# Performance work log

Hardware: AMD Instinct MI355X
Metric: run time of the kernel (lower is better)

## Reference

```python
"""One layer of a hybrid autoregressive decoder trunk with a Griffin-style gated parallel merge.

x: (BATCH, SEQ, D_MODEL) float32 residual stream -> returns (BATCH, SEQ, D_MODEL).

Per layer:
  n = RMSNorm(h)
  ONE combined input projection n @ w_in, columns partitioned into
    [short-conv B | C | h] [NSA q] [k_cmp v_cmp] [k_sel v_sel] [k_win v_win] [NSA branch gates] [merge gate conv | merge gate attn]
  mixer A: y_a = W_conv_out( B * causal_depthwise_conv3( C * h ) )
  mixer B: native sparse attention (NoPE), GQA 16 q heads / 4 kv heads, three branches
           (compressed blocks, gathered top-k selected blocks, sliding window), each with its own K/V,
           combined per head by sigmoid gates, then W_attn_out
  merged: h = h + W_o( sigmoid(g_a) * y_a + sigmoid(g_b) * y_b )
  h = h + SwiGLU(RMSNorm(h))
Final RMSNorm.
"""
import jax, jax.numpy as jnp
from jax import lax
import numpy as np

D_MODEL = 1024
BATCH = 4
SEQ = 4096
DEPTH = 1

CONV_DIM = 512
CONV_WIDTH = 3
N_HEADS = 16
N_KV_HEADS = 4
HEAD_DIM = 64
GROUP = N_HEADS // N_KV_HEADS
CMP_LEN = 32
CMP_STRIDE = 16
CMP_HIDDEN = 256
SEL_LEN = 64
SEL_TOP = 16
WINDOW = 512
Q_BLOCK = 64
N_NSA_BRANCHES = 3
D_FF = -(-8 * D_MODEL // (3 * 256)) * 256
EPS = 1e-6

Q_COLS = N_HEADS * HEAD_DIM
KV_COLS = N_KV_HEADS * HEAD_DIM
IN_SIZES = (CONV_DIM, CONV_DIM, CONV_DIM, Q_COLS,
            KV_COLS, KV_COLS, KV_COLS, KV_COLS, KV_COLS, KV_COLS,
            N_NSA_BRANCHES * N_HEADS, D_MODEL, D_MODEL)
IN_COLS = sum(IN_SIZES)


def _split_points():
    pts, acc = [], 0
    for s in IN_SIZES[:-1]:
        acc += s
        pts.append(acc)
    return pts


def rmsnorm(x, g):
    xf = x.astype(jnp.float32)
    y = xf * lax.rsqrt(jnp.mean(xf * xf, axis=-1, keepdims=True) + EPS)
    return (y * g.astype(jnp.float32)).astype(x.dtype)


def masked_softmax(s, mask):
    s = jnp.where(mask, s.astype(jnp.float32), -jnp.inf)
    m = jnp.max(s, axis=-1, keepdims=True)
    m = jnp.where(jnp.isfinite(m), m, 0.0)
    e = jnp.exp(s - m)
    return e / jnp.maximum(jnp.sum(e, axis=-1, keepdims=True), 1e-30)


def short_conv_mixer(b_gate, c_gate, h_in, conv_w, w_out):
    S = h_in.shape[1]
    u = c_gate * h_in
    up = jnp.pad(u, ((0, 0), (CONV_WIDTH - 1, 0), (0, 0)))
    conv = sum(up[:, k:k + S, :] * conv_w[k] for k in range(CONV_WIDTH))
    return (b_gate * conv) @ w_out


def compress(kv, pos, w1, w2, n_cmp):
    B = kv.shape[0]
    idx = jnp.arange(n_cmp)[:, None] * CMP_STRIDE + jnp.arange(CMP_LEN)[None, :]
    blk = kv[:, idx] + pos[None, None, :, None, :]
    blk = blk.transpose(0, 3, 1, 2, 4).reshape(B, N_KV_HEADS, n_cmp, CMP_LEN * HEAD_DIM)
    return jax.nn.gelu(blk @ w1) @ w2


def overlap_matrix(n_cmp, n_sel):
    cs = np.arange(n_cmp)[:, None] * CMP_STRIDE
    ss = np.arange(n_sel)[None, :] * SEL_LEN
    ov = np.maximum(0, np.minimum(cs + CMP_LEN, ss + SEL_LEN) - np.maximum(cs, ss))
    return jnp.asarray(ov / CMP_LEN, dtype=jnp.float32)


def nsa_attention(q, k_cmp, v_cmp, k_sel, v_sel, k_win, v_win, overlap, n_top):
    B, _, _, S, _ = q.shape
    n_cmp = k_cmp.shape[2]
    n_sel = k_sel.shape[2]
    scale = HEAD_DIM ** -0.5
    cmp_end = jnp.arange(n_cmp) * CMP_STRIDE + CMP_LEN - 1
    blk_ids = jnp.arange(n_sel)
    bi = jnp.arange(B)[:, None, None]
    hi = jnp.arange(N_KV_HEADS)[None, :, None]

    def block(b):
        q0 = b * Q_BLOCK
        qb = lax.dynamic_slice_in_dim(q, q0, Q_BLOCK, axis=3)
        t = q0 + jnp.arange(Q_BLOCK)
        s = jnp.einsum('bhgqd,bhnd->bhgqn', qb, k_cmp) * scale
        p_cmp = masked_softmax(s, cmp_end[None, :] <= t[:, None])
        o_cmp = jnp.einsum('bhgqn,bhnd->bhgqd', p_cmp.astype(v_cmp.dtype), v_cmp)
        imp = jnp.einsum('bhgqn,nm->bhqm', p_cmp, overlap)
        cur = t // SEL_LEN
        forced = (blk_ids[None, :] == 0) | (blk_ids[None, :] == cur[:, None]) | (blk_ids[None, :] == cur[:, None] - 1)
        imp = jnp.where(forced, jnp.inf, imp)
        imp = jnp.where(blk_ids[None, :] * SEL_LEN <= t[:, None], imp, -jnp.inf)
        top_val, top_idx = lax.top_k(imp, n_top)
        blk_ok = top_val > -jnp.inf
        flat = top_idx.reshape(B, N_KV_HEADS, Q_BLOCK * n_top)
        ks = k_sel[bi, hi, flat].reshape(B, N_KV_HEADS, Q_BLOCK, n_top * SEL_LEN, HEAD_DIM)
        vs = v_sel[bi, hi, flat].reshape(B, N_KV_HEADS, Q_BLOCK, n_top * SEL_LEN, HEAD_DIM)
        kpos = top_idx[..., None] * SEL_LEN + jnp.arange(SEL_LEN)
        smask = (kpos <= t[None, None, :, None, None]) & blk_ok[..., None]
        smask = smask.reshape(B, N_KV_HEADS, Q_BLOCK, n_top * SEL_LEN)
        s = jnp.einsum('bhgqd,bhqkd->bhgqk', qb, ks) * scale
        p = masked_softmax(s, smask[:, :, None])
        o_sel = jnp.einsum('bhgqk,bhqkd->bhgqd', p.astype(vs.dtype), vs)
        kw = lax.dynamic_slice_in_dim(k_win, q0, Q_BLOCK + WINDOW, axis=2)
        vw = lax.dynamic_slice_in_dim(v_win, q0, Q_BLOCK + WINDOW, axis=2)
        wpos = q0 - WINDOW + jnp.arange(Q_BLOCK + WINDOW)
        diff = t[:, None] - wpos[None, :]
        wmask = (diff >= 0) & (diff < WINDOW) & (wpos[None, :] >= 0)
        s = jnp.einsum('bhgqd,bhkd->bhgqk', qb, kw) * scale
        p = masked_softmax(s, wmask)
        o_win = jnp.einsum('bhgqk,bhkd->bhgqd', p.astype(vw.dtype), vw)
        return jnp.stack([o_cmp, o_sel, o_win], axis=0)

    out = lax.map(block, jnp.arange(S // Q_BLOCK))
    out = out.transpose(1, 2, 0, 5, 3, 4, 6)
    return out.reshape(N_NSA_BRANCHES, B, S, N_HEADS, HEAD_DIM)


def setup_inputs(seed: int = 0) -> dict:
    key = jax.random.key(seed)
    ks = jax.random.split(key, 20)
    L = DEPTH
    nrm = lambda k, shape, fan_in: jax.random.normal(k, shape, jnp.float32) * (fan_in ** -0.5)
    gain = lambda k, shape: 1.0 + 0.05 * jax.random.normal(k, shape, jnp.float32)
    return {
        "x": jax.random.normal(ks[0], (BATCH, SEQ, D_MODEL), jnp.float32),
        "w_in": nrm(ks[1], (L, D_MODEL, IN_COLS), D_MODEL),
        "conv_w": nrm(ks[2], (L, CONV_WIDTH, CONV_DIM), CONV_WIDTH),
        "w_conv_out": nrm(ks[3], (L, CONV_DIM, D_MODEL), CONV_DIM),
        "cmp_pos_k": 0.1 * jax.random.normal(ks[4], (L, CMP_LEN, HEAD_DIM), jnp.float32),
        "cmp_w1_k": nrm(ks[5], (L, CMP_LEN * HEAD_DIM, CMP_HIDDEN), CMP_LEN * HEAD_DIM),
        "cmp_w2_k": nrm(ks[6], (L, CMP_HIDDEN, HEAD_DIM), CMP_HIDDEN),
        "cmp_pos_v": 0.1 * jax.random.normal(ks[7], (L, CMP_LEN, HEAD_DIM), jnp.float32),
        "cmp_w1_v": nrm(ks[8], (L, CMP_LEN * HEAD_DIM, CMP_HIDDEN), CMP_LEN * HEAD_DIM),
        "cmp_w2_v": nrm(ks[9], (L, CMP_HIDDEN, HEAD_DIM), CMP_HIDDEN),
        "w_attn_out": nrm(ks[10], (L, Q_COLS, D_MODEL), Q_COLS),
        "w_o": nrm(ks[11], (L, D_MODEL, D_MODEL), D_MODEL),
        "g_mix": gain(ks[12], (L, D_MODEL)),
        "g_ffn": gain(ks[13], (L, D_MODEL)),
        "w_gate": nrm(ks[14], (L, D_MODEL, D_FF), D_MODEL),
        "w_up": nrm(ks[15], (L, D_MODEL, D_FF), D_MODEL),
        "w_down": nrm(ks[16], (L, D_FF, D_MODEL), D_FF),
        "g_final": gain(ks[17], (D_MODEL,)),
    }


def reference(x, w_in, conv_w, w_conv_out, cmp_pos_k, cmp_w1_k, cmp_w2_k, cmp_pos_v, cmp_w1_v, cmp_w2_v,
              w_attn_out, w_o, g_mix, g_ffn, w_gate, w_up, w_down, g_final):
    B, S, _ = x.shape
    n_cmp = (S - CMP_LEN) // CMP_STRIDE + 1
    n_sel = S // SEL_LEN
    n_top = min(SEL_TOP, n_sel)
    overlap = overlap_matrix(n_cmp, n_sel)
    split_pts = _split_points()
    h = x
    for l in range(DEPTH):
        n = rmsnorm(h, g_mix[l])
        proj = n @ w_in[l]
        (b_gate, c_gate, h_conv, q, k_c, v_c, k_s, v_s, k_w, v_w,
         g_br, g_conv, g_attn) = jnp.split(proj, split_pts, axis=-1)
        y_conv = short_conv_mixer(b_gate, c_gate, h_conv, conv_w[l], w_conv_out[l])
        q = q.reshape(B, S, N_KV_HEADS, GROUP, HEAD_DIM).transpose(0, 2, 3, 1, 4)
        kvh = lambda t: t.reshape(B, S, N_KV_HEADS, HEAD_DIM)
        k_cmp = compress(kvh(k_c), cmp_pos_k[l], cmp_w1_k[l], cmp_w2_k[l], n_cmp)
        v_cmp = compress(kvh(v_c), cmp_pos_v[l], cmp_w1_v[l], cmp_w2_v[l], n_cmp)
        selb = lambda t: kvh(t).reshape(B, n_sel, SEL_LEN, N_KV_HEADS, HEAD_DIM).transpose(0, 3, 1, 2, 4)
        winp = lambda t: jnp.pad(kvh(t).transpose(0, 2, 1, 3), ((0, 0), (0, 0), (WINDOW, 0), (0, 0)))
        o_all = nsa_attention(q, k_cmp, v_cmp, selb(k_s), selb(v_s), winp(k_w), winp(v_w), overlap, n_top)
        br_gates = jax.nn.sigmoid(g_br).reshape(B, S, N_NSA_BRANCHES, N_HEADS)
        o = jnp.einsum('bsch,cbshd->bshd', br_gates, o_all).reshape(B, S, Q_COLS)
        y_attn = o @ w_attn_out[l]
        mix = jax.nn.sigmoid(g_conv) * y_conv + jax.nn.sigmoid(g_attn) * y_attn
        h = h + mix @ w_o[l]
        n = rmsnorm(h, g_ffn[l])
        h = h + (jax.nn.silu(n @ w_gate[l]) * (n @ w_up[l])) @ w_down[l]
    return rmsnorm(h, g_final)
```

## Files before the change

kernel.hip:

```cpp
#include <hip/hip_runtime.h>
#include <hip/hip_cooperative_groups.h>
#include <cstdio>
#include <cstdint>
namespace cg = cooperative_groups;

#define LAS __attribute__((address_space(3)))
typedef unsigned short bf16_t;
typedef short bf16x8 __attribute__((ext_vector_type(8)));
typedef short s16x4 __attribute__((ext_vector_type(4)));
typedef float f32x4 __attribute__((ext_vector_type(4)));
typedef float f32x16 __attribute__((ext_vector_type(16)));
typedef unsigned u32x4 __attribute__((ext_vector_type(4)));
typedef unsigned u32x2 __attribute__((ext_vector_type(2)));
typedef float f32x2_t __attribute__((ext_vector_type(2)));
typedef __bf16 bf16x2_t __attribute__((ext_vector_type(2)));

constexpr int MTOK = 16384, DM = 1024, SEQ = 4096, NB = 4;
constexpr int PP = 6400;
constexpr int INCOLS = 6192;
constexpr int C_B = 0, C_C = 512, C_H = 1024, C_Q = 1536, C_KC = 2560, C_VC = 2816, C_KS = 3072, C_VS = 3328, C_KW = 3584, C_VW = 3840,
              C_GBR = 4096, C_GCONV = 4144, C_GATTN = 5168;
constexpr int DFF = 2816;
constexpr float EPS = 1e-6f;
constexpr float LOG2E = 1.4426950408889634f;
constexpr float QSCALE = 0.125f * LOG2E;

constexpr size_t MiB = 1u << 20;
constexpr size_t WS_PART1 = 0;
constexpr size_t WS_PART2 = 1 * MiB;
constexpr size_t WS_BIAS = 2 * MiB;
constexpr size_t WS_BAR = 2 * MiB + 65536;
constexpr size_t WS_WIN = 3 * MiB;
constexpr size_t WS_WCONV = 16 * MiB;
constexpr size_t WS_WATTN = 17 * MiB;
constexpr size_t WS_WO = 19 * MiB;
constexpr size_t WS_WUP = 21 * MiB;
constexpr size_t WS_WDOWN = 32 * MiB;
constexpr size_t WS_W1 = 38 * MiB;
constexpr size_t WS_W2 = 40 * MiB;
constexpr size_t WS_HID = 41 * MiB;
constexpr size_t WS_KCMP = 45 * MiB;
constexpr size_t WS_PROJ = 46 * MiB;
constexpr size_t WS_H1F = 46 * MiB;
constexpr size_t WS_H1B = 110 * MiB;
constexpr size_t WS_ACT = 142 * MiB;
constexpr size_t WS_NEED = 246 * MiB;
constexpr size_t OUT_BC = 32 * MiB;

constexpr int LDS_BYTES = 147456;

__device__ __forceinline__ float bf2f(unsigned short v) { return __uint_as_float(((unsigned)v) << 16); }
__device__ __forceinline__ unsigned pk2(float lo, float hi) { f32x2_t v = {lo, hi}; bf16x2_t b = __builtin_convertvector(v, bf16x2_t); return __builtin_bit_cast(unsigned, b); }
__device__ __forceinline__ float ex2(float x) { return __builtin_amdgcn_exp2f(x); }
__device__ __forceinline__ float sigmoidf_(float x) { return __builtin_amdgcn_rcpf(1.0f + ex2(-x * LOG2E)); }
__device__ __forceinline__ float lo_bf(unsigned w) { return __uint_as_float(w << 16); }
__device__ __forceinline__ float hi_bf(unsigned w) { return __uint_as_float(w & 0xffff0000u); }

namespace pg8 {
constexpr int BM = 256, BK = 64, HALF = 128, HTB = HALF * BK * 2, STAGE_BYTES = 8 * HTB, NXCD = 8, WGM = 8;
__host__ __device__ __forceinline__ int lds_byte(int r, int c) { const int st = (r >> 4) * 2 + (c >> 5), rr = r & 15, cc = c & 31, ob = rr * 64 + cc * 2; return st * 1024 + (ob ^ (((ob >> 9) & 1) << 5)); }
__host__ __device__ __forceinline__ void stage_rc(int b, int& R, int& C) { const int st = b / 1024, sb = b % 1024, swz = sb ^ (((sb >> 9) & 1) << 5); R = (st >> 1) * 16 + swz / 64; C = (st & 1) * 32 + (swz % 64) / 2; }
__host__ __device__ __forceinline__ int perm32(int rho) { const int n = rho >> 4, i = rho & 15; return 8 * (i >> 2) + 4 * n + (i & 3); }

struct Unit { int pm, pn; };
struct Gemm { const bf16_t* A; const bf16_t* Bt; int M, N, K; int lda; int a_kstep; int amode; };

struct StaticOrder {
    int nM, nN, nwg, G, c;
    __host__ __device__ void init(int M, int N, int G_, int c_) { nM = M / BM; nN = N / BM; nwg = nM * nN; G = G_; c = c_; }
    __host__ __device__ bool next(int i, Unit& u) const {
        const long L = (long)i * G + c; if (L >= nwg) return false;
        int wgid = (int)L; { const int q = nwg / NXCD, r = nwg % NXCD, xcd = wgid % NXCD, off = wgid / NXCD; wgid = (xcd < r ? xcd * (q + 1) : r * (q + 1) + (xcd - r) * q) + off; }
        const int nig = WGM * nN, gid = wgid / nig, fm = gid * WGM, gsz = (nM - fm) < WGM ? (nM - fm) : WGM;
        u.pm = fm + ((wgid % nig) % gsz); u.pn = (wgid % nig) / gsz; return true;
    }
};

__device__ __forceinline__ const char* a_tile(const Gemm& g, const Unit& u) {
    if (g.amode == 1) return (const char*)g.A + ((size_t)(u.pm >> 2) * SEQ * PP + (size_t)u.pn * 256 + (size_t)(u.pm & 3) * 64) * 2;
    if (g.amode == 2) return (const char*)g.A + ((size_t)u.pn * 4096 * 256 + (size_t)u.pm * 256 * 256) * 2;
    return (const char*)g.A + (size_t)u.pm * 256 * (size_t)g.lda * 2;
}

template <class Epi>
__device__ __forceinline__ void gemm_phase(LAS unsigned char* lds, const Gemm g, const StaticOrder& S, const Epi& E) {
#ifdef NO_GEMM
    return;
#endif
    int tid_ = threadIdx.x; asm volatile("" : "+v"(tid_));
    const int tid = tid_, wid = __builtin_amdgcn_readfirstlane(tid >> 6), lane = tid & 63, wr = wid >> 2, wc = wid & 3, fr = lane & 15, fq = lane >> 4;
    const int K = g.K, nt = K / BK;
    unsigned voffA[2], voffB[2];
#pragma unroll
    for (int i = 0; i < 2; ++i) { int R, C; stage_rc(tid * 16 + i * 8192, R, C); const int Rb = (R & ~31) + perm32(R & 31);
        voffA[i] = (unsigned)(R * g.lda + C) * 2u; voffB[i] = (unsigned)(Rb * K + C) * 2u; }
    const size_t kstepA = (size_t)g.a_kstep, kstepB = (size_t)(BK * 2);
    const size_t hstepA = (size_t)HALF * g.lda * 2, hstepB = (size_t)HALF * K * 2;
    const size_t tstepB = 2 * hstepB;
    const unsigned ldsw = (unsigned)wid * 1024u;
    const int aoff = lds_byte(wr * 64 + fr, fq * 8), boff = lds_byte(wc * 32 + fr, fq * 8);
#define PG8_SA(b, h) (((b) * 2 + (h)) * HTB)
#define PG8_SB(b, h) ((4 + (b) * 2 + (h)) * HTB)
#define PG8_STAGE(bufoff, gbase, voff) do { _Pragma("unroll") for (int _i = 0; _i < 2; ++_i) \
        __builtin_amdgcn_global_load_lds((const unsigned*)((const char*)(gbase) + (voff)[_i]), (LAS unsigned*)(lds + (bufoff) + ldsw + _i * 8192), 16, 0, 0); } while (0)
#define PG8_LDA(dst, b, h) do { _Pragma("unroll") for (int m = 0; m < 4; ++m) _Pragma("unroll") for (int k = 0; k < 2; ++k) dst[m][k] = *(const LAS bf16x8*)(lds + PG8_SA(b, h) + aoff + m * 2048 + k * 1024); } while (0)
#define PG8_LDB(dst, b, h) do { _Pragma("unroll") for (int n = 0; n < 2; ++n) _Pragma("unroll") for (int k = 0; k < 2; ++k) dst[n][k] = *(const LAS bf16x8*)(lds + PG8_SB(b, h) + boff + n * 2048 + k * 1024); } while (0)
#define PG8_MMA(ai, bj, At, Bt) do { __builtin_amdgcn_s_setprio(1); _Pragma("unroll") for (int m = 0; m < 4; ++m) _Pragma("unroll") for (int n = 0; n < 2; ++n) _Pragma("unroll") for (int k = 0; k < 2; ++k) \
        acc[ai][bj][m][n] = __builtin_amdgcn_mfma_f32_16x16x32_bf16(Bt[n][k], At[m][k], acc[ai][bj][m][n], 0, 0, 0); __builtin_amdgcn_s_setprio(0); } while (0)
#define PG8_WAIT_V(n) asm volatile("s_waitcnt vmcnt(" #n ")" ::: "memory")
#define PG8_WAIT_L(n) asm volatile("s_waitcnt lgkmcnt(" #n ")" ::: "memory")
#define PG8_BAR __builtin_amdgcn_s_barrier()
#define PG8_SCHED __builtin_amdgcn_sched_barrier(0)
    Unit cur, nxt; int ui = 0;
    if (!S.next(0, cur)) return;
    f32x4 acc[2][2][4][2];
#pragma unroll
    for (int a = 0; a < 2; ++a)
#pragma unroll
        for (int b = 0; b < 2; ++b)
#pragma unroll
            for (int m = 0; m < 4; ++m)
#pragma unroll
                for (int n = 0; n < 2; ++n) acc[a][b][m][n] = (f32x4){0.f, 0.f, 0.f, 0.f};
    bf16x8 At[4][2], B0[2][2], B1[2][2];
    const char* cA = a_tile(g, cur); const char* cB = (const char*)g.Bt + (size_t)cur.pn * tstepB;
    PG8_STAGE(PG8_SB(0, 0), cB, voffB); PG8_STAGE(PG8_SB(0, 1), cB + hstepB, voffB); PG8_STAGE(PG8_SA(0, 0), cA, voffA); PG8_STAGE(PG8_SA(0, 1), cA + hstepA, voffA);
    if (wr == 1) PG8_BAR;
    PG8_WAIT_V(2); PG8_BAR;
    PG8_STAGE(PG8_SB(1, 0), cB + kstepB, voffB); PG8_STAGE(PG8_SA(1, 0), cA + kstepA, voffA); PG8_STAGE(PG8_SB(1, 1), cB + hstepB + kstepB, voffB);
    PG8_WAIT_V(6); PG8_BAR;
    for (;;) {
        const bool has_next = S.next(ui + 1, nxt);
        const char* nA = has_next ? a_tile(g, nxt) : cA; const char* nB = has_next ? (const char*)g.Bt + (size_t)nxt.pn * tstepB : cB;
        for (int t = 0; t < nt; t += 2) {
            const bool last = (t == nt - 2);
            const char* a1 = cA + (size_t)(t + 1) * kstepA;
            const char* a2 = last ? nA : cA + (size_t)(t + 2) * kstepA; const char* b2 = last ? nB : cB + (size_t)(t + 2) * kstepB;
            const char* a3 = a2 + kstepA; const char* b3 = b2 + kstepB;
            PG8_LDB(B0, 0, 0); PG8_LDB(B1, 0, 1); PG8_SCHED; PG8_LDA(At, 0, 0); PG8_STAGE(PG8_SA(1, 1), a1 + hstepA, voffA);
            PG8_WAIT_V(8); PG8_WAIT_L(0); PG8_BAR; PG8_MMA(0, 0, At, B0); PG8_MMA(0, 1, At, B1); PG8_BAR; PG8_SCHED;
            PG8_LDA(At, 0, 1); PG8_STAGE(PG8_SB(0, 0), b2, voffB); PG8_STAGE(PG8_SB(0, 1), b2 + hstepB, voffB); PG8_STAGE(PG8_SA(0, 0), a2, voffA);
            PG8_WAIT_V(8); PG8_WAIT_L(0); PG8_BAR; PG8_MMA(1, 0, At, B0); PG8_MMA(1, 1, At, B1); PG8_BAR; PG8_SCHED;
            PG8_LDB(B0, 1, 0); PG8_LDB(B1, 1, 1); PG8_SCHED; PG8_LDA(At, 1, 0); PG8_STAGE(PG8_SA(0, 1), a2 + hstepA, voffA);
            PG8_WAIT_V(8); PG8_WAIT_L(0); PG8_BAR; PG8_MMA(0, 0, At, B0); PG8_MMA(0, 1, At, B1); PG8_BAR; PG8_SCHED;
            PG8_LDA(At, 1, 1); PG8_STAGE(PG8_SB(1, 0), b3, voffB); PG8_STAGE(PG8_SB(1, 1), b3 + hstepB, voffB); PG8_STAGE(PG8_SA(1, 0), a3, voffA);
            PG8_WAIT_V(8); PG8_WAIT_L(0); PG8_BAR; PG8_MMA(1, 0, At, B0); PG8_MMA(1, 1, At, B1); PG8_BAR; PG8_SCHED;
        }
        if (wr == 0) PG8_BAR;
        E(acc, cur, wr, wc, fr, fq);
        if (!has_next) break;
#pragma unroll
        for (int a = 0; a < 2; ++a)
#pragma unroll
            for (int b = 0; b < 2; ++b)
#pragma unroll
                for (int m = 0; m < 4; ++m)
#pragma unroll
                    for (int n = 0; n < 2; ++n) acc[a][b][m][n] = (f32x4){0.f, 0.f, 0.f, 0.f};
        cur = nxt; cA = nA; cB = nB; ++ui;
        if (wr == 1) PG8_BAR;
    }
    PG8_WAIT_V(0);
    PG8_BAR;
#undef PG8_SA
#undef PG8_SB
#undef PG8_STAGE
#undef PG8_LDA
#undef PG8_LDB
#undef PG8_MMA
#undef PG8_WAIT_V
#undef PG8_WAIT_L
#undef PG8_BAR
#undef PG8_SCHED
}

typedef f32x4 Acc[2][2][4][2];
#define EPI_LOOP_BEGIN \
    _Pragma("unroll") for (int ai = 0; ai < 2; ++ai) _Pragma("unroll") for (int m = 0; m < 4; ++m) { const int row = u.pm * BM + wr * 64 + fr + ai * HALF + m * 16; \
    _Pragma("unroll") for (int bj = 0; bj < 2; ++bj) { const f32x4 v0 = acc[ai][bj][m][0], v1 = acc[ai][bj][m][1]; const int col = u.pn * BM + bj * HALF + wc * 32 + 8 * fq;
#define EPI_LOOP_END } }
__device__ __forceinline__ u32x4 pack8(const f32x4 a, const f32x4 b) { u32x4 w; w.x = pk2(a[0], a[1]); w.y = pk2(a[2], a[3]); w.z = pk2(b[0], b[1]); w.w = pk2(b[2], b[3]); return w; }

struct EpiProj { bf16_t* O; int ldc;
    __device__ __forceinline__ void operator()(const Acc& acc, const Unit& u, int wr, int wc, int fr, int fq) const {
        EPI_LOOP_BEGIN
            *(u32x4*)(O + (size_t)row * ldc + col) = pack8(v0, v1);
        EPI_LOOP_END
    } };
__device__ __forceinline__ float gelu_tanh(float x) {
    const float z = x * (1.0f + 0.044715f * x * x) * (2.0f * 0.7978845608028654f * LOG2E);
    return x * __builtin_amdgcn_rcpf(1.0f + ex2(-z));
}
struct EpiHid { bf16_t* O; const float* bias;
    __device__ __forceinline__ void operator()(const Acc& acc, const Unit& u, int wr, int wc, int fr, int fq) const {
        EPI_LOOP_BEGIN
            const int c = col - u.pn * BM; const float* bp = bias + u.pn * 256 + c;
            const f32x4 b0 = *(const f32x4*)bp, b1 = *(const f32x4*)(bp + 4);
            f32x4 a = v0 + b0, b = v1 + b1;
#pragma unroll
            for (int j = 0; j < 4; ++j) { a[j] = gelu_tanh(a[j]); b[j] = gelu_tanh(b[j]); }
            *(u32x4*)(O + (size_t)u.pn * 4096 * 256 + (size_t)row * 256 + c) = pack8(a, b);
        EPI_LOOP_END
    } };
struct EpiCmp { bf16_t* O;
    __device__ __forceinline__ void operator()(const Acc& acc, const Unit& u, int wr, int wc, int fr, int fq) const {
        EPI_LOOP_BEGIN
            const int c = col - u.pn * BM;
            if (c < 64) { u32x4 w = pack8(v0, v1); if ((row & 255) == 255) w = (u32x4){0u, 0u, 0u, 0u};
                *(u32x4*)(O + (size_t)u.pn * 4096 * 64 + (size_t)row * 64 + c) = w; }
        EPI_LOOP_END
    } };
template <int ADD> struct EpiMix { bf16_t* mix; const bf16_t* proj; int gcol;
    __device__ __forceinline__ void operator()(const Acc& acc, const Unit& u, int wr, int wc, int fr, int fq) const {
        EPI_LOOP_BEGIN
            const u32x4 gv = *(const u32x4*)(proj + (size_t)row * PP + gcol + col);
            f32x4 a, b;
            a[0] = sigmoidf_(lo_bf(gv.x)) * v0[0]; a[1] = sigmoidf_(hi_bf(gv.x)) * v0[1]; a[2] = sigmoidf_(lo_bf(gv.y)) * v0[2]; a[3] = sigmoidf_(hi_bf(gv.y)) * v0[3];
            b[0] = sigmoidf_(lo_bf(gv.z)) * v1[0]; b[1] = sigmoidf_(hi_bf(gv.z)) * v1[1]; b[2] = sigmoidf_(lo_bf(gv.w)) * v1[2]; b[3] = sigmoidf_(hi_bf(gv.w)) * v1[3];
            bf16_t* mp = mix + (size_t)row * DM + col;
            if (ADD) { const u32x4 pv = *(const u32x4*)mp;
                a[0] += lo_bf(pv.x); a[1] += hi_bf(pv.x); a[2] += lo_bf(pv.y); a[3] += hi_bf(pv.y); b[0] += lo_bf(pv.z); b[1] += hi_bf(pv.z); b[2] += lo_bf(pv.w); b[3] += hi_bf(pv.w); }
            *(u32x4*)mp = pack8(a, b);
        EPI_LOOP_END
    } };
template <int WB> struct EpiRes { const float* base; float* hf; bf16_t* hb; float* part;
    __device__ __forceinline__ void operator()(const Acc& acc, const Unit& u, int wr, int wc, int fr, int fq) const {
#pragma unroll
        for (int ai = 0; ai < 2; ++ai)
#pragma unroll
            for (int m = 0; m < 4; ++m) { const int row = u.pm * BM + wr * 64 + fr + ai * HALF + m * 16; float ss = 0.f;
#pragma unroll
                for (int bj = 0; bj < 2; ++bj) { const int col = u.pn * BM + bj * HALF + wc * 32 + 8 * fq; const size_t off = (size_t)row * DM + col;
                    const f32x4 x0 = *(const f32x4*)(base + off), x1 = *(const f32x4*)(base + off + 4);
                    const f32x4 a = x0 + acc[ai][bj][m][0], b = x1 + acc[ai][bj][m][1];
                    *(f32x4*)(hf + off) = a; *(f32x4*)(hf + off + 4) = b;
                    if (WB) *(u32x4*)(hb + off) = pack8(a, b);
                    ss += (a[0] * a[0] + a[1] * a[1]) + (a[2] * a[2] + a[3] * a[3]) + (b[0] * b[0] + b[1] * b[1]) + (b[2] * b[2] + b[3] * b[3]); }
                ss += __shfl_xor(ss, 16); ss += __shfl_xor(ss, 32);
                if (fq == 0) part[(size_t)row * 16 + u.pn * 4 + wc] = ss; }
    } };
struct EpiUp { bf16_t* act; const float* part;
    __device__ __forceinline__ void operator()(const Acc& acc, const Unit& u, int wr, int wc, int fr, int fq) const {
#pragma unroll
        for (int ai = 0; ai < 2; ++ai)
#pragma unroll
            for (int m = 0; m < 4; ++m) { const int row = u.pm * BM + wr * 64 + fr + ai * HALF + m * 16;
                const f32x4 pp = *(const f32x4*)(part + (size_t)row * 16 + 4 * fq); float ss = (pp[0] + pp[1]) + (pp[2] + pp[3]);
                ss += __shfl_xor(ss, 16); ss += __shfl_xor(ss, 32);
                const float r = __builtin_amdgcn_rsqf(ss * (1.0f / DM) + EPS);
                f32x4 a, b;
#pragma unroll
                for (int j = 0; j < 4; ++j) { const float g0 = acc[ai][0][m][0][j] * r, u0 = acc[ai][1][m][0][j] * r, g1 = acc[ai][0][m][1][j] * r, u1 = acc[ai][1][m][1][j] * r;
                    a[j] = g0 * sigmoidf_(g0) * u0; b[j] = g1 * sigmoidf_(g1) * u1; }
                *(u32x4*)(act + (size_t)row * DFF + u.pn * 128 + wc * 32 + 8 * fq) = pack8(a, b); }
    } };
}

namespace att {
constexpr int KB0 = 0, VB0 = 16384, IMP = 32768, IMPW = 65, SELM = IMP + 4 * 64 * IMPW * 4, WMASK = SELM + 512, WSF = WMASK + 64, STEPS = WSF + 8 * 32 * 4, QFR = STEPS + 8 * 128, ATT_LDS = QFR + 8 * 4096;
static_assert(ATT_LDS <= 143360, "attention LDS");
#define MFMA32(a, b, c) __builtin_amdgcn_mfma_f32_32x32x16_bf16((a), (b), (c), 0, 0, 0)
__device__ __forceinline__ int crow(int r, int hi) { return (r & 3) + 8 * (r >> 2) + 4 * hi; }
typedef short v4i16_t __attribute__((ext_vector_type(4)));
__device__ __forceinline__ s16x4 vtr(LAS const unsigned char* p) { return __builtin_bit_cast(s16x4, __builtin_amdgcn_ds_read_tr16_b64_v4i16((LAS v4i16_t*)p)); }

struct St { float m, l; f32x16 o0, o1; };

__device__ __forceinline__ void qk_tile(f32x16& p0, f32x16& p1, LAS const unsigned char* kb, LAS const unsigned char* qf, int r, int h) {
    bf16x8 k0[4], k1[4], qv[4];
#pragma unroll
    for (int d0 = 0; d0 < 4; ++d0) { k0[d0] = *(const LAS bf16x8*)(kb + (2 * d0 + h) * 1024 + r * 16); k1[d0] = *(const LAS bf16x8*)(kb + (2 * d0 + h) * 1024 + 512 + r * 16);
        qv[d0] = *(const LAS bf16x8*)(qf + d0 * 1024); }
#pragma unroll
    for (int i = 0; i < 16; ++i) { p0[i] = 0.f; p1[i] = 0.f; }
    __builtin_amdgcn_sched_barrier(0);
#pragma unroll
    for (int d0 = 0; d0 < 4; ++d0) { p0 = MFMA32(k0[d0], qv[d0], p0); p1 = MFMA32(k1[d0], qv[d0], p1); }
}
__device__ __forceinline__ void apply_mask(f32x16& p0, f32x16& p1, unsigned long long allow, int h) {
    if (__all(allow == ~0ull)) return;
    const unsigned long long a = allow >> (4 * h); const unsigned lo = (unsigned)a, hi = (unsigned)(a >> 32);
#pragma unroll
    for (int i = 0; i < 16; ++i) { const int cb = (i & 3) + 8 * (i >> 2);
        p0[i] = ((lo >> cb) & 1u) ? p0[i] : -INFINITY; p1[i] = ((hi >> cb) & 1u) ? p1[i] : -INFINITY; }
}
__device__ __forceinline__ float rowmax32(const f32x16& p0, const f32x16& p1) {
    float a = fmaxf(p0[0], p1[0]);
#pragma unroll
    for (int i = 1; i < 16; ++i) a = fmaxf(a, fmaxf(p0[i], p1[i]));
    return fmaxf(a, __shfl_xor(a, 32));
}
__device__ __forceinline__ void pv_tile(f32x16& o0, f32x16& o1, LAS const unsigned char* vb, const f32x16& p0, const f32x16& p1, int lane, int h) {
    bf16x8 pa[4];
#pragma unroll
    for (int s = 0; s < 4; ++s) { u32x4 w;
#pragma unroll
        for (int j = 0; j < 4; ++j) { const int i0 = 8 * (s & 1) + 2 * j; w[j] = (s < 2) ? pk2(p0[i0], p0[i0 + 1]) : pk2(p1[i0], p1[i0 + 1]); }
        pa[s] = __builtin_bit_cast(bf16x8, w); }
    LAS const unsigned char* vp = vb + ((lane >> 4) & 1) * 32 + (lane & 3) * 8 + (4 * h + ((lane & 15) >> 2)) * 64;
    s16x4 l0[4], h0[4], l1[4], h1[4];
#pragma unroll
    for (int s = 0; s < 4; ++s) { l0[s] = vtr(vp + s * 1024); h0[s] = vtr(vp + s * 1024 + 512); l1[s] = vtr(vp + 4096 + s * 1024); h1[s] = vtr(vp + 4096 + s * 1024 + 512); }
    __builtin_amdgcn_sched_barrier(0);
#pragma unroll
    for (int s = 0; s < 4; ++s) {
        const bf16x8 v0 = (bf16x8){l0[s][0], l0[s][1], l0[s][2], l0[s][3], h0[s][0], h0[s][1], h0[s][2], h0[s][3]};
        const bf16x8 v1 = (bf16x8){l1[s][0], l1[s][1], l1[s][2], l1[s][3], h1[s][0], h1[s][1], h1[s][2], h1[s][3]};
        o0 = MFMA32(pa[s], v0, o0); o1 = MFMA32(pa[s], v1, o1);
    }
}
__device__ __forceinline__ void tile_online(St& st, LAS const unsigned char* kb, LAS const unsigned char* vb, LAS const unsigned char* qr, unsigned long long allow,
                                            LAS float* wsf, int lane, int r, int h) {
    f32x16 p0, p1; qk_tile(p0, p1, kb, qr, r, h); __builtin_amdgcn_sched_barrier(0); apply_mask(p0, p1, allow, h);
    const float rm = rowmax32(p0, p1), mnew = fmaxf(st.m, rm), f = ex2(st.m - mnew); st.m = mnew;
    float ls = 0.f;
#pragma unroll
    for (int i = 0; i < 16; ++i) { p0[i] = ex2(p0[i] - mnew); p1[i] = ex2(p1[i] - mnew); ls += p0[i] + p1[i]; }
    st.l = st.l * f + ls;
    if (__any(f != 1.0f)) {
        if (h == 0) wsf[r] = f;
#pragma unroll
        for (int i = 0; i < 16; ++i) { const float fi = wsf[crow(i, h)]; st.o0[i] *= fi; st.o1[i] *= fi; }
    }
    pv_tile(st.o0, st.o1, vb, p0, p1, lane, h);
}
__device__ __forceinline__ void tile_stats(float& m, float& l, LAS const unsigned char* kb, LAS const unsigned char* qr, unsigned long long allow, int r, int h) {
    f32x16 p0, p1; qk_tile(p0, p1, kb, qr, r, h); __builtin_amdgcn_sched_barrier(0); apply_mask(p0, p1, allow, h);
    const float rm = rowmax32(p0, p1), mnew = fmaxf(m, rm), f = ex2(m - mnew); m = mnew;
    float ls = 0.f;
#pragma unroll
    for (int i = 0; i < 16; ++i) ls += ex2(p0[i] - mnew) + ex2(p1[i] - mnew);
    l = l * f + ls;
}
__device__ __forceinline__ void tile_exact(f32x16& o0, f32x16& o1, float m, float invl, LAS const unsigned char* kb, LAS const unsigned char* vb, LAS const unsigned char* qr,
                                           unsigned long long allow, LAS float* impw  , float& carry, int j, int lane, int r, int h) {
    f32x16 p0, p1; qk_tile(p0, p1, kb, qr, r, h); __builtin_amdgcn_sched_barrier(0); apply_mask(p0, p1, allow, h);
#pragma unroll
    for (int i = 0; i < 16; ++i) { p0[i] = ex2(p0[i] - m) * invl; p1[i] = ex2(p1[i] - m) * invl; }
#pragma unroll
    for (int pos = 0; pos < 8; ++pos) {
        const int half = pos >> 2, r4 = pos & 3;
        const float P0 = half ? p1[4 * r4] : p0[4 * r4], P1 = half ? p1[4 * r4 + 1] : p0[4 * r4 + 1], P2 = half ? p1[4 * r4 + 2] : p0[4 * r4 + 2], P3 = half ? p1[4 * r4 + 3] : p0[4 * r4 + 3];
        const float a = (P0 + P1) + (P2 + 0.5f * P3), b = 0.5f * P3;
        const float bx = __shfl_xor(b, 32);
        const float add = h ? bx : carry;
        impw[16 * j + 2 * pos + h] = a + add;
        carry = bx;
    }
    pv_tile(o0, o1, vb, p0, p1, lane, h);
}

__device__ __forceinline__ void qk_tile_c(f32x16& p0, f32x16& p1, LAS const unsigned char* kb, LAS const unsigned char* qf, const f32x16& c, int r, int h) {
    bf16x8 k0[4], k1[4], qv[4];
#pragma unroll
    for (int d0 = 0; d0 < 4; ++d0) { k0[d0] = *(const LAS bf16x8*)(kb + (2 * d0 + h) * 1024 + r * 16); k1[d0] = *(const LAS bf16x8*)(kb + (2 * d0 + h) * 1024 + 512 + r * 16);
        qv[d0] = *(const LAS bf16x8*)(qf + d0 * 1024); }
    __builtin_amdgcn_sched_barrier(0);
    p0 = MFMA32(k0[0], qv[0], c); p1 = MFMA32(k1[0], qv[0], c);
#pragma unroll
    for (int d0 = 1; d0 < 4; ++d0) { p0 = MFMA32(k0[d0], qv[d0], p0); p1 = MFMA32(k1[d0], qv[d0], p1); }
}
__device__ __forceinline__ unsigned long long lowmask(int n);
__device__ __forceinline__ void soft_pv(St& st, f32x16& x0, f32x16& x1, float cx, LAS const unsigned char* vb, bool first, int kind, int tq,
                                        LAS float* wsf, int lane, int r, int h) {
    if (first) st.m = cx;
    else { const float d = st.m - cx;
        if (__any(d != 0.f)) {
#pragma unroll
            for (int i = 0; i < 16; ++i) { x0[i] -= d; x1[i] -= d; } } }
    if (kind) apply_mask(x0, x1, kind == 1 ? lowmask(tq + 1) : ~lowmask(tq + 1), h);
    const float rm = rowmax32(x0, x1);
    if (first) {
        const float dl = (rm > -INFINITY) ? rm : 0.f; st.m += dl;
#pragma unroll
        for (int i = 0; i < 16; ++i) { x0[i] -= dl; x1[i] -= dl; }
    } else if (__any(rm > 8.0f)) {
        const float dl = fmaxf(rm, 0.f), f = ex2(-dl); st.m += dl; st.l *= f;
        if (h == 0) wsf[r] = f;
#pragma unroll
        for (int i = 0; i < 16; ++i) { x0[i] -= dl; x1[i] -= dl; }
#pragma unroll
        for (int i = 0; i < 16; ++i) { const float fi = wsf[crow(i, h)]; st.o0[i] *= fi; st.o1[i] *= fi; }
    }
    float ls = 0.f;
#pragma unroll
    for (int i = 0; i < 16; ++i) { x0[i] = ex2(x0[i]); x1[i] = ex2(x1[i]); ls += x0[i] + x1[i]; }
    st.l += ls;
    pv_tile(st.o0, st.o1, vb, x0, x1, lane, h);
}
__device__ __forceinline__ unsigned long long lowmask(int n) { return n >= 64 ? ~0ull : ((1ull << n) - 1ull); }

__device__ __forceinline__ void attn_unit(LAS unsigned char* lds, bf16_t* proj, const bf16_t* kcmp, const bf16_t* vcmp, int bh, int qb, int skipw) {
    int tid_ = threadIdx.x; asm volatile("" : "+v"(tid_));
    const int tid = tid_, lane = tid & 63, r = lane & 31, h = lane >> 5, wid = __builtin_amdgcn_readfirstlane(tid >> 6);
    const int b = bh >> 2, hk = bh & 3, g = wid >> 1, tq = (wid & 1) * 32 + r;
    const size_t row = (size_t)b * SEQ + (size_t)qb * 64 + tq;
    const int t = qb * 64 + tq;
    bf16_t* qp = proj + row * PP + C_Q + (hk * 4 + g) * 64;
    LAS unsigned char* qr = lds + QFR + wid * 4096 + lane * 16;
#pragma unroll
    for (int d0 = 0; d0 < 4; ++d0) *(LAS bf16x8*)(qr + d0 * 1024) = *(const bf16x8*)(qp + d0 * 16 + h * 8);
    float gate[3];
#pragma unroll
    for (int c = 0; c < 3; ++c) gate[c] = sigmoidf_(bf2f(proj[row * PP + C_GBR + c * 16 + hk * 4 + g]));
#ifdef GATE2X
    if (GATE2X & 1) gate[0] *= 2.f; if (GATE2X & 2) gate[1] *= 2.f; if (GATE2X & 4) gate[2] *= 2.f;
#endif
#ifdef GATEZ
// ... 236 lines not shown
    __syncthreads();
}

struct Args {
    const float *x, *w_in, *conv_w, *w_conv_out, *pos_k, *w1_k, *w2_k, *pos_v, *w1_v, *w2_v, *w_attn_out, *w_o, *g_mix, *g_ffn, *w_gate, *w_up, *w_down, *g_final;
    float* out; unsigned char* ws; int probe; int pad;
};

__global__ void __launch_bounds__(512, 2) nsa_fwd(Args a) {
    extern __shared__ __attribute__((aligned(16))) unsigned char lds_raw[];
    LAS unsigned char* lds = (LAS unsigned char*)lds_raw;
    cg::grid_group grid = cg::this_grid();
    const int tid = threadIdx.x, lane = tid & 63, wave = __builtin_amdgcn_readfirstlane(tid >> 6);
    const int G = gridDim.x, bx = blockIdx.x;
    const int vcu = (G % 8 == 0) ? (bx % 8) * (G / 8) + bx / 8 : bx;
    unsigned char* ws = a.ws;
    volatile LAS unsigned* bst = (volatile LAS unsigned*)(lds + 143360);
    if (tid < 2) bst[tid] = 0u;
    __syncthreads();
    const XcdBarrier gbar = xcd_barrier_post((unsigned*)(ws + WS_BAR), bst);
#define SEAM() xcd_barrier(gbar)
    float* part1 = (float*)(ws + WS_PART1); float* part2 = (float*)(ws + WS_PART2); float* cbias = (float*)(ws + WS_BIAS);
    bf16_t* Win = (bf16_t*)(ws + WS_WIN); bf16_t* Wconv = (bf16_t*)(ws + WS_WCONV); bf16_t* Wattn = (bf16_t*)(ws + WS_WATTN); bf16_t* Wo = (bf16_t*)(ws + WS_WO);
    bf16_t* Wup = (bf16_t*)(ws + WS_WUP); bf16_t* Wdown = (bf16_t*)(ws + WS_WDOWN); bf16_t* W1 = (bf16_t*)(ws + WS_W1); bf16_t* W2 = (bf16_t*)(ws + WS_W2);
    bf16_t* hid = (bf16_t*)(ws + WS_HID); bf16_t* kcmp = (bf16_t*)(ws + WS_KCMP); bf16_t* proj = (bf16_t*)(ws + WS_PROJ);
    float* h1f = (float*)(ws + WS_H1F); bf16_t* h1b = (bf16_t*)(ws + WS_H1B); bf16_t* act = (bf16_t*)(ws + WS_ACT);
    bf16_t* nb = (bf16_t*)a.out; bf16_t* mix = (bf16_t*)a.out; bf16_t* bc = (bf16_t*)((unsigned char*)a.out + OUT_BC);

    {
        LAS float* scr = (LAS float*)(lds + wave * 16384);
        const int gw = vcu * 8 + wave, NGW = G * 8;
        constexpr int I_IN = 16 * 194, I_CONV = 8 * 32, I_ATT = 16 * 32, I_O = 16 * 32, I_G = 16 * 88, I_U = 16 * 88, I_D = 44 * 32, I_1 = 32 * 8, I_2 = 4 * 2;
        constexpr int NITEMS = I_IN + I_CONV + I_ATT + I_O + 2 * I_1 + 2 * I_2;
        for (int it = gw; it < NITEMS; it += NGW) {
            int q = it;
            if (q < I_IN) { const int kb = q / 194, nbk = q % 194, n0 = 32 * nbk; const float cs = (n0 >= C_Q && n0 < C_KC) ? QSCALE : 1.0f;
                transpose_item(a.w_in, 1024, INCOLS, Win, 1024, 64 * kb, n0, n0, a.g_mix, cs, scr, lane); continue; } q -= I_IN;
            if (q < I_CONV) { const int kb = q / 32, nbk = q % 32; transpose_item(a.w_conv_out, 512, 1024, Wconv, 512, 64 * kb, 32 * nbk, 32 * nbk, nullptr, 1.f, scr, lane); continue; } q -= I_CONV;
            if (q < I_ATT) { const int kb = q / 32, nbk = q % 32; transpose_item(a.w_attn_out, 1024, 1024, Wattn, 1024, 64 * kb, 32 * nbk, 32 * nbk, nullptr, 1.f, scr, lane); continue; } q -= I_ATT;
            if (q < I_O) { const int kb = q / 32, nbk = q % 32; transpose_item(a.w_o, 1024, 1024, Wo, 1024, 64 * kb, 32 * nbk, 32 * nbk, nullptr, 1.f, scr, lane); continue; } q -= I_O;
            if (q < I_1) { const int kb = q / 8, nbk = q % 8; transpose_item(a.w1_k, 2048, 256, W1, 2048, 64 * kb, 32 * nbk, 32 * nbk, nullptr, 1.f, scr, lane); continue; } q -= I_1;
            if (q < I_1) { const int kb = q / 8, nbk = q % 8; transpose_item(a.w1_v, 2048, 256, W1, 2048, 64 * kb, 32 * nbk, 256 + 32 * nbk, nullptr, 1.f, scr, lane); continue; } q -= I_1;
            if (q < I_2) { const int kb = q / 2, nbk = q % 2; transpose_item(a.w2_k, 256, 64, W2, 256, 64 * kb, 32 * nbk, 32 * nbk, nullptr, 1.f, scr, lane); continue; } q -= I_2;
            { const int kb = q / 2, nbk = q % 2; transpose_item(a.w2_v, 256, 64, W2, 256, 64 * kb, 32 * nbk, 256 + 32 * nbk, nullptr, 1.f, scr, lane); }
        }
        const int gt = vcu * 512 + tid, NGT = G * 512;
        for (int i = gt; i < 192 * 1024 / 8; i += NGT) *(u32x4*)(Win + (size_t)6208 * 1024 + (size_t)i * 8) = (u32x4){0u, 0u, 0u, 0u};
        for (int i = gt; i < 2 * 192 * 256 / 8; i += NGT) { const int half = i / (192 * 256 / 8), o = i % (192 * 256 / 8);
            *(u32x4*)(W2 + (size_t)(half * 256 + 64) * 256 + (size_t)o * 8) = (u32x4){0u, 0u, 0u, 0u}; }
        for (int m = gw; m < MTOK; m += NGW) {
            const f32x4* xr = (const f32x4*)(a.x + (size_t)m * DM) + lane; f32x4 v[4]; float s = 0.f;
#pragma unroll
            for (int j = 0; j < 4; ++j) { v[j] = xr[64 * j]; s += (v[j][0] * v[j][0] + v[j][1] * v[j][1]) + (v[j][2] * v[j][2] + v[j][3] * v[j][3]); }
            const float rstd = __builtin_amdgcn_rsqf(wave_sum(s) * (1.0f / DM) + EPS);
            u32x2* o8 = (u32x2*)(nb + (size_t)m * DM) + lane;
#pragma unroll
            for (int j = 0; j < 4; ++j) { u32x2 w; w.x = pk2(v[j][0] * rstd, v[j][1] * rstd); w.y = pk2(v[j][2] * rstd, v[j][3] * rstd); o8[64 * j] = w; }
        }
        if (bx < 2) {
            const float* pos = bx ? a.pos_v : a.pos_k; const float* w1 = bx ? a.w1_v : a.w1_k;
            const int j = tid & 255, part = tid >> 8; float s = 0.f;
            for (int k = part * 1024; k < part * 1024 + 1024; ++k) s += pos[k] * w1[(size_t)k * 256 + j];
            LAS float* red = (LAS float*)(lds + 8 * 16384);
            if (part == 1) red[j] = s;
            __syncthreads();
            if (part == 0) cbias[bx * 256 + j] = s + red[j];
        }
    }
    if (a.probe == 0x7fffffff) grid.sync();
    SEAM();
    {
        const int ncols1 = (G > 64) ? 6144 : PP;
        pg8::Gemm g{nb, Win, MTOK, ncols1, DM, DM, 128, 0}; pg8::StaticOrder S; S.init(MTOK, ncols1, G, bx);
        pg8::EpiProj E{proj, PP};
        pg8::gemm_phase(lds, g, S, E);
    }
    SEAM();
    {
        {
            pg8::Gemm g{proj + C_KC, W1, 4096, 512, 2048, 16 * PP, PP * 2, 1}; pg8::StaticOrder S; S.init(4096, 512, G, bx);
            pg8::EpiHid E{hid, cbias};
            pg8::gemm_phase(lds, g, S, E);
        }
        int wb = bx, wn = G; if (G > 64) { wb = bx - 32; wn = G - 32; }
        if (wb >= 0) {
            for (int it = wb * 512 + tid; it < MTOK * 64; it += wn * 512) {
                const int row = it >> 6, ch = (it & 63) * 8, t = row & (SEQ - 1);
                const bf16_t* pr = proj + (size_t)row * PP;
                float accv[8];
#pragma unroll
                for (int j = 0; j < 8; ++j) accv[j] = 0.f;
#pragma unroll
                for (int k = 0; k < 3; ++k) { const int dt = 2 - k;
                    if (t - dt >= 0) { const u32x4 cv = *(const u32x4*)(pr - (size_t)dt * PP + C_C + ch), hv = *(const u32x4*)(pr - (size_t)dt * PP + C_H + ch);
                        const f32x4 w0 = *(const f32x4*)(a.conv_w + k * 512 + ch), w1 = *(const f32x4*)(a.conv_w + k * 512 + ch + 4);
                        accv[0] += w0[0] * lo_bf(cv.x) * lo_bf(hv.x); accv[1] += w0[1] * hi_bf(cv.x) * hi_bf(hv.x); accv[2] += w0[2] * lo_bf(cv.y) * lo_bf(hv.y); accv[3] += w0[3] * hi_bf(cv.y) * hi_bf(hv.y);
                        accv[4] += w1[0] * lo_bf(cv.z) * lo_bf(hv.z); accv[5] += w1[1] * hi_bf(cv.z) * hi_bf(hv.z); accv[6] += w1[2] * lo_bf(cv.w) * lo_bf(hv.w); accv[7] += w1[3] * hi_bf(cv.w) * hi_bf(hv.w); } }
                const u32x4 bv = *(const u32x4*)(pr + C_B + ch);
                u32x4 o; o.x = pk2(accv[0] * lo_bf(bv.x), accv[1] * hi_bf(bv.x)); o.y = pk2(accv[2] * lo_bf(bv.y), accv[3] * hi_bf(bv.y));
                o.z = pk2(accv[4] * lo_bf(bv.z), accv[5] * hi_bf(bv.z)); o.w = pk2(accv[6] * lo_bf(bv.w), accv[7] * hi_bf(bv.w));
                *(u32x4*)(bc + (size_t)row * 512 + ch) = o;
            }
        }
        if (G > 64 && wb >= 0) {
            { pg8::Gemm g{nb, Win + (size_t)6144 * 1024, MTOK, 256, DM, DM, 128, 0}; pg8::StaticOrder S; S.init(MTOK, 256, wn, wb);
              pg8::EpiProj E{proj + 6144, PP}; pg8::gemm_phase(lds, g, S, E); }
            __syncthreads();
            LAS float* scr = (LAS float*)(lds + wave * 16384);
            constexpr int I_G = 16 * 88, I_U = 16 * 88, I_D = 44 * 32;
            for (int it = wb * 8 + wave; it < I_G + I_U + I_D; it += wn * 8) {
                int q = it;
                if (q < I_G) { const int kb = q / 88, nbk = q % 88, n0 = 32 * nbk; transpose_item(a.w_gate, 1024, DFF, Wup, 1024, 64 * kb, n0, (n0 / 128) * 256 + (n0 % 128), a.g_ffn, 1.f, scr, lane); continue; } q -= I_G;
                if (q < I_U) { const int kb = q / 88, nbk = q % 88, n0 = 32 * nbk; transpose_item(a.w_up, 1024, DFF, Wup, 1024, 64 * kb, n0, (n0 / 128) * 256 + 128 + (n0 % 128), a.g_ffn, 1.f, scr, lane); continue; } q -= I_U;
                { const int kb = q / 32, nbk = q % 32; transpose_item(a.w_down, DFF, 1024, Wdown, DFF, 64 * kb, 32 * nbk, 32 * nbk, nullptr, 1.f, scr, lane); }
            }
        }
    }
    {
        pg8::Gemm g{hid, W2, 4096, 512, 256, 256, 128, 2}; pg8::StaticOrder S; S.init(4096, 512, G, bx);
        pg8::EpiCmp E{kcmp};
        pg8::gemm_phase(lds, g, S, E);
    }
    SEAM();
    {
        for (int v = vcu; v < 256; v += G) {
            const int bh = v >> 4, s = v & 15;
#pragma unroll 1
            for (int i = 0; i < 4; ++i) { const int qb = (i == 0) ? 63 - s : (i == 1) ? 32 + s : (i == 2) ? 31 - s : s;
#if defined(PROBE_ATT2) || defined(PROBE_NOLD)
                att::attn_unit(lds, proj, kcmp, kcmp + 4096 * 64, bh, qb, a.probe);
#endif
                att::attn_unit(lds, proj, kcmp, kcmp + 4096 * 64, bh, qb, 0);
            }
        }
    }
    SEAM();
    {
        { pg8::Gemm g{bc, Wconv, MTOK, DM, 512, 512, 128, 0}; pg8::StaticOrder S; S.init(MTOK, DM, G, bx);
          pg8::EpiMix<0> E{mix, proj, C_GCONV}; pg8::gemm_phase(lds, g, S, E); }
        { pg8::Gemm g{proj + C_Q, Wattn, MTOK, DM, DM, PP, 128, 0}; pg8::StaticOrder S; S.init(MTOK, DM, G, bx);
          pg8::EpiMix<1> E{mix, proj, C_GATTN}; pg8::gemm_phase(lds, g, S, E); }
    }
    SEAM();
    {
        pg8::Gemm g{mix, Wo, MTOK, DM, DM, DM, 128, 0}; pg8::StaticOrder S; S.init(MTOK, DM, G, bx);
        pg8::EpiRes<1> E{a.x, h1f, h1b, part1}; pg8::gemm_phase(lds, g, S, E);
    }
    SEAM();
    {
        pg8::Gemm g{h1b, Wup, MTOK, 2 * DFF, DM, DM, 128, 0}; pg8::StaticOrder S; S.init(MTOK, 2 * DFF, G, bx);
        pg8::EpiUp E{act, part1}; pg8::gemm_phase(lds, g, S, E);
    }
    SEAM();
    {
        pg8::Gemm g{act, Wdown, MTOK, DM, DFF, DFF, 128, 0}; pg8::StaticOrder S; S.init(MTOK, DM, G, bx);
        pg8::EpiRes<0> E{h1f, a.out, nullptr, part2}; pg8::gemm_phase(lds, g, S, E);
    }
    SEAM();
#ifdef PROBE_SYNC
    for (int i = 0; i < 8 * a.probe; ++i) grid.sync();
#endif
    {
        for (int it = bx * 512 + tid; it < MTOK * 256; it += G * 512) {
            const int row = it >> 8, c4 = (it & 255) * 4;
            const f32x4* pp = (const f32x4*)(part2 + (size_t)row * 16); float ss = 0.f;
#pragma unroll
            for (int j = 0; j < 4; ++j) { const f32x4 p = pp[j]; ss += (p[0] + p[1]) + (p[2] + p[3]); }
            const float r = __builtin_amdgcn_rsqf(ss * (1.0f / DM) + EPS);
            f32x4 v = *(f32x4*)(a.out + (size_t)row * DM + c4); const f32x4 gf = *(const f32x4*)(a.g_final + c4);
            v = v * r * gf; *(f32x4*)(a.out + (size_t)row * DM + c4) = v;
        }
    }
}

extern "C" void kernel_launch(void* const* d_in, const int* in_sizes, int n_in, void* d_out, int out_size, void* d_ws, size_t ws_size, hipStream_t stream) {
    static int grid = 0;
    if (grid == 0) {
        if (n_in != 18 || out_size != MTOK * DM || ws_size < WS_NEED) { fprintf(stderr, "kernel_launch: unexpected shapes (n_in %d out %d ws %zu)\n", n_in, out_size, ws_size); grid = -1; return; }
        int dev = 0, cus = 0, per_cu = 0;
        (void)hipGetDevice(&dev);
        (void)hipDeviceGetAttribute(&cus, hipDeviceAttributeMultiprocessorCount, dev);
        (void)hipFuncSetAttribute((const void*)nsa_fwd, hipFuncAttributeMaxDynamicSharedMemorySize, LDS_BYTES);
        (void)hipOccupancyMaxActiveBlocksPerMultiprocessor(&per_cu, (const void*)nsa_fwd, 512, LDS_BYTES);
        if (per_cu < 1) { fprintf(stderr, "kernel_launch: occupancy query says %d blocks/CU\n", per_cu); grid = -1; return; }
        grid = cus;
    }
    if (grid < 0) return;
    (void)hipMemsetAsync((unsigned char*)d_ws + WS_BAR, 0, 16384, stream);
    Args a{};
    a.x = (const float*)d_in[0]; a.w_in = (const float*)d_in[1]; a.conv_w = (const float*)d_in[2]; a.w_conv_out = (const float*)d_in[3];
    a.pos_k = (const float*)d_in[4]; a.w1_k = (const float*)d_in[5]; a.w2_k = (const float*)d_in[6];
    a.pos_v = (const float*)d_in[7]; a.w1_v = (const float*)d_in[8]; a.w2_v = (const float*)d_in[9];
    a.w_attn_out = (const float*)d_in[10]; a.w_o = (const float*)d_in[11]; a.g_mix = (const float*)d_in[12]; a.g_ffn = (const float*)d_in[13];
    a.w_gate = (const float*)d_in[14]; a.w_up = (const float*)d_in[15]; a.w_down = (const float*)d_in[16]; a.g_final = (const float*)d_in[17];
    a.out = (float*)d_out; a.ws = (unsigned char*)d_ws; a.probe = 1; a.pad = 0;
    void* args[] = {&a};
    hipError_t e = hipLaunchCooperativeKernel((void*)nsa_fwd, dim3(grid), dim3(512), args, LDS_BYTES, stream);
    if (e != hipSuccess) fprintf(stderr, "kernel_launch: cooperative launch failed: %s (grid %d)\n", hipGetErrorString(e), grid);
}
```

Baseline: 1.233 ms.

## Fuse final RMSNorm into down-projection epilogue via per-row-block counters

When the grid has 256 workgroups, the down-projection GEMM gets a fused epilogue. It adds the residual, computes per-row partial sums of squares, and publishes them to a global buffer. It then spins on a per-row-block atomic counter until all four column tiles of that row block have arrived, and applies the final RMSNorm scale and gain before writing the output once. This removes the last grid-wide barrier and the separate pass that re-reads and re-writes the full fp32 output. The cost is a cross-workgroup spin-wait that relies on every tile being co-resident with exactly one tile per workgroup, plus a timeout flag and a larger workspace memset.

New measurement: 1.211 ms. About the same (-1.8%).

```diff
diff --git a/kernel.hip b/kernel.hip
--- a/kernel.hip
+++ b/kernel.hip
@@ -82,6 +82,8 @@
     return (const char*)g.A + (size_t)u.pm * 256 * (size_t)g.lda * 2;
 }
 
+template <class T, class = void> struct is_fused { static constexpr bool value = false; };
+template <class T> struct is_fused<T, decltype((void)T::FUSED)> { static constexpr bool value = true; };
 template <class Epi>
 __device__ __forceinline__ void gemm_phase(LAS unsigned char* lds, const Gemm g, const StaticOrder& S, const Epi& E) {
 #ifdef NO_GEMM
@@ -147,7 +149,7 @@
             PG8_WAIT_V(8); PG8_WAIT_L(0); PG8_BAR; PG8_MMA(1, 0, At, B0); PG8_MMA(1, 1, At, B1); PG8_BAR; PG8_SCHED;
         }
         if (wr == 0) PG8_BAR;
-        E(acc, cur, wr, wc, fr, fq);
+        if constexpr (!is_fused<Epi>::value) E(acc, cur, wr, wc, fr, fq);
         if (!has_next) break;
 #pragma unroll
         for (int a = 0; a < 2; ++a)
@@ -162,6 +164,7 @@
     }
     PG8_WAIT_V(0);
     PG8_BAR;
+    if constexpr (is_fused<Epi>::value) E.fused(acc, cur, wr, wc, fr, fq, lds, wid, lane);
 #undef PG8_SA
 #undef PG8_SB
 #undef PG8_STAGE
@@ -254,6 +257,55 @@
                     a[j] = g0 * sigmoidf_(g0) * u0; b[j] = g1 * sigmoidf_(g1) * u1; }
                 *(u32x4*)(act + (size_t)row * DFF + u.pn * 128 + wc * 32 + 8 * fq) = pack8(a, b); }
     } };
+struct EpiFinal { static constexpr bool FUSED = true;
+    const float* base; float* out; const float* gfin; unsigned* xbuf; unsigned* cnt; unsigned* tmo;
+    __device__ __forceinline__ void operator()(const Acc&, const Unit&, int, int, int, int) const {}
+    __device__ __forceinline__ void fused(f32x4 (&acc)[2][2][4][2], const Unit& u, int wr, int wc, int fr, int fq, LAS unsigned char* lds, int wid, int lane) const {
+        LAS float* P = (LAS float*)lds;
+        LAS float* S = (LAS float*)(lds + 8192);
+        LAS unsigned* flag = (LAS unsigned*)(lds + 8192 + 2048);
+#pragma unroll
+        for (int ai = 0; ai < 2; ++ai)
+#pragma unroll
+            for (int m = 0; m < 4; ++m) { const int rl = ai * HALF + wr * 64 + m * 16 + fr; const int row = u.pm * BM + rl; float ss = 0.f;
+#pragma unroll
+                for (int bj = 0; bj < 2; ++bj) { const int col = u.pn * BM + bj * HALF + wc * 32 + 8 * fq; const size_t off = (size_t)row * DM + col;
+                    const f32x4 x0 = *(const f32x4*)(base + off), x1 = *(const f32x4*)(base + off + 4);
+                    const f32x4 a = x0 + acc[ai][bj][m][0], b = x1 + acc[ai][bj][m][1]; acc[ai][bj][m][0] = a; acc[ai][bj][m][1] = b;
+                    ss += (a[0] * a[0] + a[1] * a[1]) + (a[2] * a[2] + a[3] * a[3]) + (b[0] * b[0] + b[1] * b[1]) + (b[2] * b[2] + b[3] * b[3]); }
+                ss += __shfl_xor(ss, 16); ss += __shfl_xor(ss, 32);
+                if (fq == 0) P[rl * 4 + wc] = ss; }
+        asm volatile("s_waitcnt lgkmcnt(0)" ::: "memory"); __builtin_amdgcn_s_barrier(); asm volatile("" ::: "memory");
+        const int rl = wid * 32 + (lane & 31);
+        if (lane < 32) { const float tot = (P[rl * 4 + 0] + P[rl * 4 + 1]) + (P[rl * 4 + 2] + P[rl * 4 + 3]);
+            __hip_atomic_store(xbuf + ((size_t)(u.pm * BM + rl) * 4 + u.pn), __float_as_uint(tot), __ATOMIC_RELAXED, __HIP_MEMORY_SCOPE_AGENT); }
+        asm volatile("s_waitcnt vmcnt(0)" ::: "memory");
+        if (lane == 0) __hip_atomic_fetch_add(cnt + 64 * u.pm, 1u, __ATOMIC_RELAXED, __HIP_MEMORY_SCOPE_AGENT);
+        if (wid == 0) {
+            unsigned sp = 0u;
+            for (;;) {
+                if ((unsigned)__builtin_amdgcn_readfirstlane(__hip_atomic_load(cnt + 64 * u.pm, __ATOMIC_RELAXED, __HIP_MEMORY_SCOPE_AGENT)) >= 32u) break;
+                __builtin_amdgcn_s_sleep(2);
+                if (++sp > (1u << 20)) { if (lane == 0) __hip_atomic_store(tmo, 1u, __ATOMIC_RELAXED, __HIP_MEMORY_SCOPE_AGENT); break; }
+            }
+            __builtin_amdgcn_fence(__ATOMIC_ACQUIRE, "agent");
+            if (lane == 0) flag[0] = 1u;
+        }
+        asm volatile("s_waitcnt vmcnt(0) lgkmcnt(0)" ::: "memory"); __builtin_amdgcn_s_barrier(); asm volatile("" ::: "memory");
+        if (lane < 32) { const unsigned* sl = xbuf + (size_t)(u.pm * BM + rl) * 4; float tot = 0.f;
+#pragma unroll
+            for (int t = 0; t < 4; ++t) tot += __uint_as_float(__hip_atomic_load(sl + t, __ATOMIC_RELAXED, __HIP_MEMORY_SCOPE_AGENT));
+            S[rl] = __builtin_amdgcn_rsqf(tot * (1.0f / DM) + EPS); }
+        asm volatile("s_waitcnt lgkmcnt(0)" ::: "memory"); __builtin_amdgcn_s_barrier(); asm volatile("" ::: "memory");
+#pragma unroll
+        for (int bj = 0; bj < 2; ++bj) { const int col = u.pn * BM + bj * HALF + wc * 32 + 8 * fq;
+            const f32x4 g0 = *(const f32x4*)(gfin + col), g1 = *(const f32x4*)(gfin + col + 4);
+#pragma unroll
+            for (int ai = 0; ai < 2; ++ai)
+#pragma unroll
+                for (int m = 0; m < 4; ++m) { const int rl2 = ai * HALF + wr * 64 + m * 16 + fr; const float rs = S[rl2]; const size_t off = (size_t)(u.pm * BM + rl2) * DM + col;
+                    *(f32x4*)(out + off) = acc[ai][bj][m][0] * rs * g0; *(f32x4*)(out + off + 4) = acc[ai][bj][m][1] * rs * g1; } }
+    } };
 }
 
 namespace att {
@@ -796,14 +848,17 @@
         pg8::EpiUp E{act, part1}; pg8::gemm_phase(lds, g, S, E);
     }
     SEAM();
+    if (G == 256) {
+        pg8::Gemm g{act, Wdown, MTOK, DM, DFF, DFF, 128, 0}; pg8::StaticOrder S; S.init(MTOK, DM, G, bx);
+        pg8::EpiFinal E{h1f, a.out, a.g_final, (unsigned*)part2, (unsigned*)(ws + WS_BAR) + 4096, (unsigned*)(ws + WS_BAR) + XB_TMO};
+        pg8::gemm_phase(lds, g, S, E);
+        return;
+    }
     {
         pg8::Gemm g{act, Wdown, MTOK, DM, DFF, DFF, 128, 0}; pg8::StaticOrder S; S.init(MTOK, DM, G, bx);
         pg8::EpiRes<0> E{h1f, a.out, nullptr, part2}; pg8::gemm_phase(lds, g, S, E);
     }
     SEAM();
-#ifdef PROBE_SYNC
-    for (int i = 0; i < 8 * a.probe; ++i) grid.sync();
-#endif
     {
         for (int it = bx * 512 + tid; it < MTOK * 256; it += G * 512) {
             const int row = it >> 8, c4 = (it & 255) * 4;
@@ -830,7 +885,7 @@
         grid = cus;
     }
     if (grid < 0) return;
-    (void)hipMemsetAsync((unsigned char*)d_ws + WS_BAR, 0, 16384, stream);
+    (void)hipMemsetAsync((unsigned char*)d_ws + WS_BAR, 0, 32768, stream);
     Args a{};
     a.x = (const float*)d_in[0]; a.w_in = (const float*)d_in[1]; a.conv_w = (const float*)d_in[2]; a.w_conv_out = (const float*)d_in[3];
     a.pos_k = (const float*)d_in[4]; a.w1_k = (const float*)d_in[5]; a.w2_k = (const float*)d_in[6];
```
